# Performance work log

Measured on AMD Instinct MI355X. Metric: run time of the kernel, lower is better.

Reference implementation:

```python
import math
import jax, jax.numpy as jnp
from jax import lax

D_MODEL = 1024
BATCH = 4
SEQ = 8192
DEPTH = 2
DEC_BATCH = 4
DEC_SEQ = 4096

EPS = 1e-6
RG_WIDTH = D_MODEL // 2
RG_BLOCKS = 8
RG_BLOCK_DIM = RG_WIDTH // RG_BLOCKS
RG_CONV_W = 4
RG_C = 8.0
DA_HEADS = 8
DA_HEAD_DIM = 64
DA_WIDTH = DA_HEADS * DA_HEAD_DIM
DILATED_PATTERNS = ((128, 1), (512, 4), (2048, 16))
DA_HALF_STEPS = 64
DA_BLOCK = 64
AB_IN_COLS = 2 * RG_WIDTH + 3 * DA_WIDTH
MLA_HEADS = 16
MLA_Q_RANK = 384
MLA_KV_RANK = 256
MLA_NOPE = 64
MLA_ROPE = 32
MLA_V = 64
MLA_QK = MLA_NOPE + MLA_ROPE
MLA_IN_COLS = MLA_Q_RANK + MLA_KV_RANK + MLA_ROPE
MLA_Q_BLOCK = 128
ROPE_THETA = 10000.0
FFN_HIDDEN = int(math.ceil(8 * D_MODEL / 3 / 256) * 256)
NEG_BIG = -1e30
N_AB = (DEPTH + 1) // 2
N_C = DEPTH // 2


def _rmsnorm(x, g):
    xf = x.astype(jnp.float32)
    y = xf * lax.rsqrt(jnp.mean(xf * xf, axis=-1, keepdims=True) + EPS)
    return (y * g.astype(jnp.float32)).astype(x.dtype)


def _swiglu(h, w_gate, w_up, w_down):
    return (jax.nn.silu(h @ w_gate) * (h @ w_up)) @ w_down


def _depthwise_conv(x, w):
    C = x.shape[-1]
    return lax.conv_general_dilated(
        x, w[:, None, :], window_strides=(1,), padding=[(2, 1)],
        dimension_numbers=("NWC", "WIO", "NWC"), feature_group_count=C)


def _lin_combine(c1, c2):
    a1, b1 = c1
    a2, b2 = c2
    return a1 * a2, a2 * b1 + b2


def _rglru_direction(x, w_a, b_a, w_i, b_i, lam, reverse):
    B, S, C = x.shape
    xb = x.reshape(B, S, RG_BLOCKS, RG_BLOCK_DIM)
    r = jax.nn.sigmoid(jnp.einsum("bshi,hij->bshj", xb, w_a).reshape(B, S, C) + b_a)
    gi = jax.nn.sigmoid(jnp.einsum("bshi,hij->bshj", xb, w_i).reshape(B, S, C) + b_i)
    log_a = -RG_C * r * jax.nn.softplus(-lam.astype(jnp.float32))
    a = jnp.exp(log_a)
    u = jnp.sqrt(-jnp.expm1(2.0 * log_a)) * (gi * x)
    _, h = lax.associative_scan(_lin_combine, (a, u), reverse=reverse, axis=1)
    return h


def _dilated_branch(q, k, v, dil, slopes):
    B, S, H, Dh = q.shape
    L = S // dil
    nb = -(-L // DA_BLOCK)
    Lp = nb * DA_BLOCK

    def to_res(t):
        return t.reshape(B, L, dil, H, Dh).transpose(0, 2, 1, 3, 4)

    qr = jnp.pad(to_res(q), ((0, 0), (0, 0), (0, Lp - L), (0, 0), (0, 0)))
    qr = qr.reshape(B, dil, nb, DA_BLOCK, H, Dh)

    def windows(t):
        tp = jnp.pad(to_res(t), ((0, 0), (0, 0), (DA_BLOCK, Lp - L + DA_BLOCK), (0, 0), (0, 0)))
        tp = tp.reshape(B, dil, nb + 2, DA_BLOCK, H, Dh)
        return jnp.concatenate([tp[:, :, :-2], tp[:, :, 1:-1], tp[:, :, 2:]], axis=3)

    kw = windows(k)
    vw = windows(v)
    s = jnp.einsum("bdnqhc,bdnkhc->bdnhqk", qr, kw,
                   preferred_element_type=jnp.float32) * (1.0 / math.sqrt(Dh))
    qi = jnp.arange(nb)[:, None] * DA_BLOCK + jnp.arange(DA_BLOCK)[None, :]
    kj = jnp.arange(nb)[:, None] * DA_BLOCK - DA_BLOCK + jnp.arange(3 * DA_BLOCK)[None, :]
    rel = kj[:, None, :] - qi[:, :, None]
    valid = (jnp.abs(rel) <= DA_HALF_STEPS) & (kj[:, None, :] >= 0) & (kj[:, None, :] < L)
    dist = (dil * jnp.abs(rel)).astype(jnp.float32)
    bias = -slopes[None, :, None, None] * dist[:, None, :, :]
    s = jnp.where(valid[:, None, :, :], s + bias, NEG_BIG)
    lse = jax.nn.logsumexp(s, axis=-1)
    p = jnp.exp(s - lse[..., None])
    o = jnp.einsum("bdnhqk,bdnkhc->bdnqhc", p, vw.astype(jnp.float32))
    o = o.reshape(B, dil, Lp, H, Dh)[:, :, :L].transpose(0, 2, 1, 3, 4).reshape(B, S, H, Dh)
    lse = lse.transpose(0, 1, 2, 4, 3).reshape(B, dil, Lp, H)[:, :, :L]
    lse = lse.transpose(0, 2, 1, 3).reshape(B, S, H)
    return o, lse


def _alibi_slopes(n):
    return jnp.asarray([2.0 ** (-8.0 * (h + 1) / n) for h in range(n)], dtype=jnp.float32)


def _mixer_ab(h, w_in, conv_w, conv_b, w_a, b_a, w_i, b_i, lam, w_out):
    B, S, _ = h.shape
    proj = h @ w_in
    xr, gate, q, k, v = jnp.split(proj, 5, axis=-1)
    xr = (_depthwise_conv(xr, conv_w) + conv_b).astype(jnp.float32)
    hr = (_rglru_direction(xr, w_a[0], b_a[0], w_i[0], b_i[0], lam[0], False)
          + _rglru_direction(xr, w_a[1], b_a[1], w_i[1], b_i[1], lam[1], True))
    y_rnn = jax.nn.gelu(gate.astype(jnp.float32)) * hr
    q = q.reshape(B, S, DA_HEADS, DA_HEAD_DIM)
    k = k.reshape(B, S, DA_HEADS, DA_HEAD_DIM)
    v = v.reshape(B, S, DA_HEADS, DA_HEAD_DIM)
    slopes = _alibi_slopes(DA_HEADS)
    outs, lses = [], []
    for _, dil in DILATED_PATTERNS:
        o_g, lse_g = _dilated_branch(q, k, v, dil, slopes)
        outs.append(o_g)
        lses.append(lse_g)
    wgt = jax.nn.softmax(jnp.stack(lses, axis=0), axis=0)
    o = jnp.sum(wgt[..., None] * jnp.stack(outs, axis=0), axis=0)
    y = jnp.concatenate([y_rnn, o.reshape(B, S, DA_WIDTH)], axis=-1).astype(h.dtype)
    return y @ w_out


def _rope_tables(S):
    inv_freq = 1.0 / (ROPE_THETA ** (jnp.arange(0, MLA_ROPE, 2, dtype=jnp.float32) / MLA_ROPE))
    ang = jnp.arange(S, dtype=jnp.float32)[:, None] * inv_freq[None, :]
    return jnp.cos(ang), jnp.sin(ang)


def _rope(t, cos, sin):
    t = t.astype(jnp.float32)
    t1, t2 = jnp.split(t, 2, axis=-1)
    c = cos[None, :, None, :]
    s = sin[None, :, None, :]
    return jnp.concatenate([t1 * c - t2 * s, t1 * s + t2 * c], axis=-1)


def _mixer_mla(h, w_in, q_norm, w_qb, kv_norm, w_kvb, w_out, cos, sin):
    B, S, _ = h.shape
    proj = h @ w_in
    cq = proj[..., :MLA_Q_RANK]
    ckv = proj[..., MLA_Q_RANK:MLA_Q_RANK + MLA_KV_RANK]
    k_rope = proj[..., MLA_Q_RANK + MLA_KV_RANK:]
    qh = (_rmsnorm(cq, q_norm) @ w_qb).reshape(B, S, MLA_HEADS, MLA_QK)
    kvh = (_rmsnorm(ckv, kv_norm) @ w_kvb).reshape(B, S, MLA_HEADS, MLA_NOPE + MLA_V)
    q = jnp.concatenate([qh[..., :MLA_NOPE].astype(jnp.float32),
                         _rope(qh[..., MLA_NOPE:], cos, sin)], axis=-1)
    kr = _rope(k_rope[:, :, None, :], cos, sin)
    k = jnp.concatenate([kvh[..., :MLA_NOPE].astype(jnp.float32),
                         jnp.broadcast_to(kr, (B, S, MLA_HEADS, MLA_ROPE))], axis=-1)
    v = kvh[..., MLA_NOPE:].astype(jnp.float32)
    scale = 1.0 / math.sqrt(MLA_QK)
    nq = S // MLA_Q_BLOCK
    qb = q.reshape(B, nq, MLA_Q_BLOCK, MLA_HEADS, MLA_QK).transpose(1, 0, 2, 3, 4)

    def attend(qblk):
        s = jnp.einsum("bqhc,bkhc->bhqk", qblk, k) * scale
        p = jax.nn.softmax(s, axis=-1)
        return jnp.einsum("bhqk,bkhc->bqhc", p, v)

    o = lax.map(attend, qb)
    o = o.transpose(1, 0, 2, 3, 4).reshape(B, S, MLA_HEADS * MLA_V).astype(h.dtype)
    return o @ w_out


def _trunk(x, norm_mix, norm_ffn, norm_final,
           ab_w_in, ab_conv_w, ab_conv_b, rg_w_a, rg_b_a, rg_w_i, rg_b_i, rg_lam, ab_w_out,
           mla_w_in, mla_q_norm, mla_w_qb, mla_kv_norm, mla_w_kvb, mla_w_out,
           ffn_w_gate, ffn_w_up, ffn_w_down):
    S = x.shape[1]
    cos, sin = _rope_tables(S)
    for layer in range(DEPTH):
        h = _rmsnorm(x, norm_mix[layer])
        j = layer // 2
        if layer % 2 == 0:
            y = _mixer_ab(h, ab_w_in[j], ab_conv_w[j], ab_conv_b[j], rg_w_a[j], rg_b_a[j],
                          rg_w_i[j], rg_b_i[j], rg_lam[j], ab_w_out[j])
        else:
            y = _mixer_mla(h, mla_w_in[j], mla_q_norm[j], mla_w_qb[j], mla_kv_norm[j],
                           mla_w_kvb[j], mla_w_out[j], cos, sin)
        x = x + y
        h = _rmsnorm(x, norm_ffn[layer])
        x = x + _swiglu(h, ffn_w_gate[layer], ffn_w_up[layer], ffn_w_down[layer])
    return _rmsnorm(x, norm_final)


def setup_inputs(seed: int = 0) -> dict:
    key = jax.random.key(seed)
    ks = jax.random.split(key, 32)
    f32 = jnp.float32

    def w(k, shape, fan_in, gain=1.0):
        return jax.random.normal(k, shape, f32) * (gain * fan_in ** -0.5)

    def gain(k, shape):
        return 1.0 + 0.02 * jax.random.normal(k, shape, f32)

    def bias(k, shape):
        return 0.02 * jax.random.normal(k, shape, f32)

    a0 = jax.random.uniform(ks[12], (N_AB, 2, RG_WIDTH), f32, 0.9, 0.999)
    return {
        "x_prompt": jax.random.normal(ks[0], (BATCH, SEQ, D_MODEL), f32),
        "x_sample": jax.random.normal(ks[1], (DEC_BATCH, DEC_SEQ, D_MODEL), f32),
        "norm_mix": gain(ks[2], (DEPTH, D_MODEL)),
        "norm_ffn": gain(ks[3], (DEPTH, D_MODEL)),
        "norm_final": gain(ks[4], (D_MODEL,)),
        "ab_w_in": w(ks[5], (N_AB, D_MODEL, AB_IN_COLS), D_MODEL),
        "ab_conv_w": w(ks[6], (N_AB, RG_CONV_W, RG_WIDTH), RG_CONV_W),
        "ab_conv_b": bias(ks[7], (N_AB, RG_WIDTH)),
        "rg_w_a": w(ks[8], (N_AB, 2, RG_BLOCKS, RG_BLOCK_DIM, RG_BLOCK_DIM), RG_BLOCK_DIM),
        "rg_b_a": bias(ks[9], (N_AB, 2, RG_WIDTH)),
        "rg_w_i": w(ks[10], (N_AB, 2, RG_BLOCKS, RG_BLOCK_DIM, RG_BLOCK_DIM), RG_BLOCK_DIM),
        "rg_b_i": bias(ks[11], (N_AB, 2, RG_WIDTH)),
        "rg_lam": jnp.log(a0) - jnp.log1p(-a0),
        "ab_w_out": w(ks[13], (N_AB, RG_WIDTH + DA_WIDTH, D_MODEL), RG_WIDTH + DA_WIDTH, 0.5),
        "mla_w_in": w(ks[14], (N_C, D_MODEL, MLA_IN_COLS), D_MODEL),
        "mla_q_norm": gain(ks[15], (N_C, MLA_Q_RANK)),
        "mla_w_qb": w(ks[16], (N_C, MLA_Q_RANK, MLA_HEADS * MLA_QK), MLA_Q_RANK),
        "mla_kv_norm": gain(ks[17], (N_C, MLA_KV_RANK)),
        "mla_w_kvb": w(ks[18], (N_C, MLA_KV_RANK, MLA_HEADS * (MLA_NOPE + MLA_V)), MLA_KV_RANK),
        "mla_w_out": w(ks[19], (N_C, MLA_HEADS * MLA_V, D_MODEL), MLA_HEADS * MLA_V, 0.5),
        "ffn_w_gate": w(ks[20], (DEPTH, D_MODEL, FFN_HIDDEN), D_MODEL),
        "ffn_w_up": w(ks[21], (DEPTH, D_MODEL, FFN_HIDDEN), D_MODEL),
        "ffn_w_down": w(ks[22], (DEPTH, FFN_HIDDEN, D_MODEL), FFN_HIDDEN, 0.5),
    }


def reference(x_prompt, x_sample, norm_mix, norm_ffn, norm_final,
              ab_w_in, ab_conv_w, ab_conv_b, rg_w_a, rg_b_a, rg_w_i, rg_b_i, rg_lam, ab_w_out,
              mla_w_in, mla_q_norm, mla_w_qb, mla_kv_norm, mla_w_kvb, mla_w_out,
              ffn_w_gate, ffn_w_up, ffn_w_down):
    params = (norm_mix, norm_ffn, norm_final,
              ab_w_in, ab_conv_w, ab_conv_b, rg_w_a, rg_b_a, rg_w_i, rg_b_i, rg_lam, ab_w_out,
              mla_w_in, mla_q_norm, mla_w_qb, mla_kv_norm, mla_w_kvb, mla_w_out,
              ffn_w_gate, ffn_w_up, ffn_w_down)
    y_prompt = _trunk(x_prompt, *params)
    y_sample = _trunk(x_sample, *params)
    return (y_prompt, y_sample)
```

## Files before the change

### kernel.hip

```cpp
#include <hip/hip_runtime.h>
#include <hip/hip_cooperative_groups.h>
#include <cstdint>
#include <cstdio>
namespace cg = cooperative_groups;

#ifndef SINGLE_LAUNCH
#define SINGLE_LAUNCH 1
#endif

typedef unsigned short u16;
typedef short bf16x8 __attribute__((ext_vector_type(8)));
typedef short s16x4 __attribute__((ext_vector_type(4)));
typedef float f32x16 __attribute__((ext_vector_type(16)));
typedef float f32x4 __attribute__((ext_vector_type(4)));
typedef float f32x2 __attribute__((ext_vector_type(2)));
typedef unsigned u32x4 __attribute__((ext_vector_type(4)));
typedef unsigned u32x2 __attribute__((ext_vector_type(2)));
typedef __bf16 bf2_t __attribute__((ext_vector_type(2)));
#define DI __device__ __forceinline__
#define VT ((int)(threadIdx.x & 255))
#define MFMA32(a, b, c) __builtin_amdgcn_mfma_f32_32x32x16_bf16((a), (b), (c), 0, 0, 0)

constexpr int M_TOT = 49152, M_P = 32768, DM = 1024, FH = 2816;
constexpr float LOG2E = 1.4426950408889634f;
// ... 328 lines not shown
    if (wid < 2) {
      const int dir = wid, ch = lane, c = cb * 64 + ch;
      float* Ab = dir == 0 ? A0 : A1; float* Ub = dir == 0 ? U0 : U1;
      if (!FINAL) {
        float h = 0.f, P = 1.f;
#pragma unroll 16
        for (int kk = 0; kk < 64; ++kk) { const int t = dir == 0 ? kk : 63 - kk; const float a = Ab[t * 64 + ch], u = Ub[t * 64 + ch]; h = a * h + u; P *= a; }
        SUM[(size_t)((gc * 2 + dir) * 2 + 0) * 512 + c] = P; SUM[(size_t)((gc * 2 + dir) * 2 + 1) * 512 + c] = h;
      } else {
        float h = CARRY[(size_t)(gc * 2 + dir) * 512 + c];
#pragma unroll 16
        for (int kk = 0; kk < 64; ++kk) { const int t = dir == 0 ? kk : 63 - kk; const float a = Ab[t * 64 + ch], u = Ub[t * 64 + ch]; h = a * h + u; Ub[t * 64 + ch] = h; }
      }
    }
    if (FINAL) {
      __syncthreads();
#pragma unroll
      for (int i = 0; i < 2; ++i) {
        const int c = tid + 256 * i, t = c >> 3, ch8 = c & 7;
        const f32x4 ha = *(const f32x4*)(U0 + t * 64 + ch8 * 8), hb = *(const f32x4*)(U0 + t * 64 + ch8 * 8 + 4);
        const f32x4 hc = *(const f32x4*)(U1 + t * 64 + ch8 * 8), hd = *(const f32x4*)(U1 + t * 64 + ch8 * 8 + 4);
        float hs[8] = {ha[0] + hc[0], ha[1] + hc[1], ha[2] + hc[2], ha[3] + hc[3], hb[0] + hd[0], hb[1] + hd[1], hb[2] + hd[2], hb[3] + hd[3]};
        float yv[8];
#pragma unroll
        for (int j = 0; j < 8; ++j) {
          const unsigned wv = rg[i][j >> 1];
          const float gt = __uint_as_float((j & 1) ? (wv & 0xffff0000u) : (wv << 16));
          const float ge = gt * sigmoidf_(1.5957691216057308f * (gt + 0.044715f * gt * gt * gt));
          yv[j] = ge * hs[j];
        }
        u32x4 o = {pk2(yv[0], yv[1]), pk2(yv[2], yv[3]), pk2(yv[4], yv[5]), pk2(yv[6], yv[7])};
        *(u32x4*)(Y + (size_t)(m0 + t) * 1024 + cb * 64 + ch8 * 8) = o;
      }
    }
#pragma unroll
    for (int i = 0; i < 3; ++i) rr[i] = rrn[i];
#pragma unroll
    for (int i = 0; i < 2; ++i) rg[i] = rgn[i];
  }
}

DI void rg_carry_phase(const Params& p, int bid, int nb) {
  const float* __restrict__ SUM = (const float*)(p.ws + OFF_SUM);
  float* __restrict__ CARRY = (float*)(p.ws + OFF_CARRY);
  for (int idx = bid * 256 + VT; idx < 8192; idx += nb * 256) {
    const int c = idx & 511, dir = (idx >> 9) & 1, seq = idx >> 10;
    const int gc0 = seq < 4 ? seq * 128 : 512 + (seq - 4) * 64, nch = seq < 4 ? 128 : 64;
    float carry = 0.f;
    for (int k0 = 0; k0 < nch; k0 += 8) {
      float P[8], Hh[8];
#pragma unroll
      for (int j = 0; j < 8; ++j) { const int k = k0 + j, gc = dir == 0 ? gc0 + k : gc0 + nch - 1 - k; P[j] = SUM[(size_t)((gc * 2 + dir) * 2 + 0) * 512 + c]; Hh[j] = SUM[(size_t)((gc * 2 + dir) * 2 + 1) * 512 + c]; }
#pragma unroll
      for (int j = 0; j < 8; ++j) { const int k = k0 + j, gc = dir == 0 ? gc0 + k : gc0 + nch - 1 - k; CARRY[(size_t)(gc * 2 + dir) * 512 + c] = carry; carry = P[j] * carry + Hh[j]; }
    }
  }
}

DI void dil_tile_info(int ti, int m0, int& d, int& u0) {
  if (ti < 5) { d = 16; u0 = m0 - 1024 + ti * 512; } else if (ti < 13) { d = 4; u0 = m0 - 256 + (ti - 5) * 128; } else { d = 1; u0 = m0 - 64 + (ti - 13) * 32; }
}
DI void dilated_phase(const Params& p, char* lds, int gw, int nw) {
  const int lane = VT & 63, wid = VT >> 6, r32 = lane & 31, hi = lane >> 5;
  u16* Vl = (u16*)(lds + wid * 6144);
  const unsigned vbase = (unsigned)(uintptr_t)Vl;
  const int li = lane & 15, tq = li >> 2, tp = li & 3, g1 = (lane >> 4) & 1;
  const unsigned trb = vbase + (4 * hi + tq) * 192 + (16 * g1 + 4 * tp) * 2;
  const u16* PROJ = (const u16*)(p.ws + OFF_PROJ);
  u16* Y = (u16*)(p.ws + OFF_Y);
  const int vrow = lane >> 3, vch = lane & 7;
  for (int id = gw; id < 12288; id += nw) {
    const int res = id & 15, h = (id >> 4) & 7, sp = id >> 7;
    const int m0 = sp * 512 + res;
    int seq_lo, S; row_info(sp * 512, seq_lo, S); const int seq_hi = seq_lo + S;
    const int mq = m0 + 16 * r32;
    bf16x8 qf[4];
#pragma unroll
    for (int ks = 0; ks < 4; ++ks) qf[ks] = *(const bf16x8*)(PROJ + (size_t)mq * 2560 + 1024 + h * 64 + ks * 16 + 8 * hi);
    const float slope2 = exp2f(-(float)(h + 1)) * LOG2E;
    const float c1 = 0.125f * LOG2E;
    float m_run = -1e30f, l_run = 0.f; f32x16 o0 = {}, o1 = {};
    const u16* kbase = PROJ + 1536 + h * 64 + 8 * hi;
    const u16* vbaseg = PROJ + 2048 + h * 64 + vch * 8;
    bf16x8 kf[4]; u32x4 vr[4];
    { int d, u0; dil_tile_info(0, m0, d, u0);
      const int ur = min(max(u0 + d * r32, seq_lo), seq_hi - 1);
#pragma unroll
      for (int ks = 0; ks < 4; ++ks) kf[ks] = *(const bf16x8*)(kbase + (size_t)ur * 2560 + ks * 16);
#pragma unroll
      for (int i = 0; i < 4; ++i) { const int uv = min(max(u0 + d * (vrow + 8 * i), seq_lo), seq_hi - 1); vr[i] = *(const u32x4*)(vbaseg + (size_t)uv * 2560); } }
#pragma unroll 1
    for (int ti = 0; ti < 33; ++ti) {
      int d, u0; dil_tile_info(ti, m0, d, u0);
#pragma unroll
      for (int i = 0; i < 4; ++i) *(u32x4*)(Vl + (vrow + 8 * i) * 96 + vch * 8) = vr[i];
      f32x16 pt = {};
#pragma unroll
      for (int ks = 0; ks < 4; ++ks) pt = MFMA32(kf[ks], qf[ks], pt);
      if (ti + 1 < 33) {
        int dn, un; dil_tile_info(ti + 1, m0, dn, un);
        const int ur = min(max(un + dn * r32, seq_lo), seq_hi - 1);
#pragma unroll
        for (int ks = 0; ks < 4; ++ks) kf[ks] = *(const bf16x8*)(kbase + (size_t)ur * 2560 + ks * 16);
#pragma unroll
        for (int i = 0; i < 4; ++i) { const int uv = min(max(un + dn * (vrow + 8 * i), seq_lo), seq_hi - 1); vr[i] = *(const u32x4*)(vbaseg + (size_t)uv * 2560); }
      }
      const s16x4 l00 = tr_read_o<0>(trb), h00 = tr_read_o<8 * 192>(trb), l01 = tr_read_o<64>(trb), h01 = tr_read_o<8 * 192 + 64>(trb);
      const s16x4 l10 = tr_read_o<16 * 192>(trb), h10 = tr_read_o<24 * 192>(trb), l11 = tr_read_o<16 * 192 + 64>(trb), h11 = tr_read_o<24 * 192 + 64>(trb);
      const float fd = (float)d, lim = 64.f * fd;
      const float fdu0 = (float)(u0 - mq + d * 4 * hi);
      const float lo_ = fmaxf((float)(seq_lo - mq), -lim), hi_ = fminf((float)(seq_hi - 1 - mq), lim);
      const float mid = 0.5f * (lo_ + hi_), hw = 0.5f * (hi_ - lo_);
      const float gdu0 = fdu0 - mid;
      float pmax = -INFINITY;
#pragma unroll
      for (int reg = 0; reg < 16; ++reg) {
        const float cf = (float)((reg & 3) + 8 * (reg >> 2));
        const float du = fmaf(fd, cf, fdu0), g = fmaf(fd, cf, gdu0);
        const float tv = (__builtin_fabsf(g) <= hw) ? fmaf(__builtin_fabsf(du), -slope2, pt[reg] * c1) : -INFINITY;
        pt[reg] = tv; pmax = max_nn(pmax, tv);
      }
      pmax = pl32_max(pmax);
      if (__any(pmax > m_run)) {
        const float mn = fmaxf(m_run, pmax), alpha = __builtin_amdgcn_exp2f(m_run - mn);
        m_run = mn; l_run *= alpha;
#pragma unroll
        for (int reg = 0; reg < 16; ++reg) { o0[reg] *= alpha; o1[reg] *= alpha; }
      }
      float ps = 0.f;
#pragma unroll
      for (int reg = 0; reg < 16; ++reg) { pt[reg] = __builtin_amdgcn_exp2f(pt[reg] - m_run); ps += pt[reg]; }
      ps = pl32_sum(ps);
      l_run += ps;
      const bf16x8 pb0 = pack8(pt, 0), pb1 = pack8(pt, 1);
      LGKM0();
      o0 = MFMA32(cat4(l00, h00), pb0, o0); o0 = MFMA32(cat4(l10, h10), pb1, o0);
      o1 = MFMA32(cat4(l01, h01), pb0, o1); o1 = MFMA32(cat4(l11, h11), pb1, o1);
    }
    const float inv = 1.f / l_run;
    u16* yo = Y + (size_t)mq * 1024 + 512 + h * 64 + 4 * hi;
#pragma unroll
    for (int g = 0; g < 4; ++g) {
      u32x2 w0 = {pk2(o0[4 * g] * inv, o0[4 * g + 1] * inv), pk2(o0[4 * g + 2] * inv, o0[4 * g + 3] * inv)};
      u32x2 w1 = {pk2(o1[4 * g] * inv, o1[4 * g + 1] * inv), pk2(o1[4 * g + 2] * inv, o1[4 * g + 3] * inv)};
      *(u32x2*)(yo + 8 * g) = w0; *(u32x2*)(yo + 32 + 8 * g) = w1;
    }
  }
}

DI void mla_norm_phase(const Params& p, int gw, int nw) {
  const int lane = threadIdx.x & 63;
  const u16* P2 = (const u16*)(p.ws + OFF_P2);
  u16* CQN = (u16*)(p.ws + OFF_CQN); u16* CKVN = (u16*)(p.ws + OFF_CKVN); u16* KR = (u16*)(p.ws + OFF_KR);
  const float* ct = (const float*)(p.ws + OFF_COS); const float* st = (const float*)(p.ws + OFF_SIN);
  for (int m = gw; m < M_TOT; m += nw) {
    const u16* src = P2 + (size_t)m * 768;
    float q[6], kv[4]; float sq = 0.f, skv = 0.f;
#pragma unroll
    for (int i = 0; i < 6; ++i) { q[i] = bf2f(src[i * 64 + lane]); sq += q[i] * q[i]; }
#pragma unroll
    for (int i = 0; i < 4; ++i) { kv[i] = bf2f(src[384 + i * 64 + lane]); skv += kv[i] * kv[i]; }
#pragma unroll
    for (int o = 32; o > 0; o >>= 1) { sq += __shfl_xor(sq, o); skv += __shfl_xor(skv, o); }
    const float rq = rsqrtf(sq * (1.f / 384.f) + 1e-6f), rkv = rsqrtf(skv * (1.f / 256.f) + 1e-6f);
#pragma unroll
    for (int i = 0; i < 6; ++i) CQN[(size_t)m * 384 + i * 64 + lane] = f2bf(q[i] * rq * p.q_norm[i * 64 + lane]);
#pragma unroll
    for (int i = 0; i < 4; ++i) CKVN[(size_t)m * 256 + i * 64 + lane] = f2bf(kv[i] * rkv * p.kv_norm[i * 64 + lane]);
    if (lane < 16) {
      const int pos = m < M_P ? (m & 8191) : ((m - M_P) & 4095);
      const float t1 = bf2f(src[640 + lane]), t2 = bf2f(src[656 + lane]);
      const float c = ct[pos * 16 + lane], s = st[pos * 16 + lane];
      KR[(size_t)m * 32 + lane] = f2bf(t1 * c - t2 * s); KR[(size_t)m * 32 + 16 + lane] = f2bf(t1 * s + t2 * c);
    }
  }
}

constexpr int KP = 104, VP = 96;
DI void mla_unit(const Params& p, char* lds, int seqbase, int S, int h, int qb, int half) {
  const int tid = VT, lane = tid & 63, wid = tid >> 6, r32 = lane & 31, hi = lane >> 5;
  u16* Kl = (u16*)lds;
  u16* Vl = (u16*)(lds + 3 * 64 * KP * 2);
  const unsigned vbase = (unsigned)(uintptr_t)Vl;
  const int li = lane & 15, tq = li >> 2, tp = li & 3, g1 = (lane >> 4) & 1;
  const unsigned trb = vbase + (4 * hi + tq) * (VP * 2) + (16 * g1 + 4 * tp) * 2;
  const u16* Q = (const u16*)(p.ws + OFF_Q); const u16* KV = (const u16*)(p.ws + OFF_KV); const u16* KR = (const u16*)(p.ws + OFF_KR);
  u16* O = (u16*)(p.ws + OFF_O);
  const float* ct = (const float*)(p.ws + OFF_COS); const float* st = (const float*)(p.ws + OFF_SIN);
  const int pos = qb * 128 + wid * 32 + r32, qrow = seqbase + pos;
  bf16x8 qf[6];
#pragma unroll
  for (int d0 = 0; d0 < 6; ++d0) qf[d0] = *(const bf16x8*)(Q + (size_t)qrow * 1536 + h * 96 + d0 * 16 + 8 * hi);
  const float C = 0.10206207261596577f * LOG2E;
#pragma unroll
  for (int j = 0; j < 8; ++j) {
    const float c = ct[pos * 16 + 8 * hi + j], s = st[pos * 16 + 8 * hi + j];
    const float t1 = bfs2f(qf[4][j]), t2 = bfs2f(qf[5][j]);
    qf[4][j] = (short)f2bf((t1 * c - t2 * s) * C); qf[5][j] = (short)f2bf((t1 * s + t2 * c) * C);
  }
#pragma unroll
  for (int d0 = 0; d0 < 4; ++d0)
#pragma unroll
    for (int j = 0; j < 8; ++j) qf[d0][j] = (short)f2bf(bfs2f(qf[d0][j]) * C);
  const u16* ksrc[3]; int kdst[3];
#pragma unroll
  for (int i = 0; i < 3; ++i) {
    const int idx = tid + 256 * i, row = idx / 12, c = idx - row * 12;
    ksrc[i] = c < 8 ? KV + (size_t)(seqbase + row) * 2048 + h * 128 + c * 8 : KR + (size_t)(seqbase + row) * 32 + (c - 8) * 8;
    kdst[i] = row * KP + c * 8;
  }
  const int kstride[3] = {0, 0, 0}; (void)kstride;
  const int vrow = tid >> 3, vc = tid & 7;
  const u16* vsrc = KV + (size_t)(seqbase + vrow) * 2048 + h * 128 + 64 + vc * 8;
  const int vdst = vrow * VP + vc * 8;
  size_t kadv[3];
#pragma unroll
  for (int i = 0; i < 3; ++i) { const int idx = tid + 256 * i, row = idx / 12, c = idx - row * 12; (void)row; kadv[i] = c < 8 ? (size_t)64 * 2048 : (size_t)64 * 32; }
  float l_run = 0.f; f32x16 o0 = {}, o1 = {}, negm = {};
  const int nkt = S >> 6;
  u32x4 rk[3], rv[2];
#define MLA_GLOAD(T) do { _Pragma("unroll") for (int i = 0; i < 3; ++i) rk[i] = *(const u32x4*)(ksrc[i] + (size_t)(T) * kadv[i]); \
    rv[0] = *(const u32x4*)(vsrc + (size_t)(T) * 64 * 2048); rv[1] = *(const u32x4*)(vsrc + (size_t)(T) * 64 * 2048 + (size_t)32 * 2048); } while (0)
#define MLA_LSTORE(B) do { u16* kd = Kl + (B) * 64 * KP; u16* vd = Vl + (B) * 64 * VP; _Pragma("unroll") for (int i = 0; i < 3; ++i) *(u32x4*)(kd + kdst[i]) = rk[i]; \
    *(u32x4*)(vd + vdst) = rv[0]; *(u32x4*)(vd + vdst + 32 * VP) = rv[1]; } while (0)
  MLA_GLOAD(0); MLA_LSTORE(0);
  MLA_GLOAD(1); MLA_LSTORE(1);
  __syncthreads();
  int cur = 0, nx2 = 2;
#pragma unroll 1
  for (int kt = 0; kt < nkt; ++kt) {
    if (kt + 2 < nkt) MLA_GLOAD(kt + 2);
    const u16* kl = Kl + cur * 64 * KP + r32 * KP + 8 * hi;
    f32x16 p0, p1;
    { const bf16x8 k0 = *(const bf16x8*)(kl), k1 = *(const bf16x8*)(kl + 32 * KP);
      p0 = MFMA32(k0, qf[0], negm); p1 = MFMA32(k1, qf[0], negm); }
#pragma unroll
    for (int d0 = 1; d0 < 6; ++d0) {
      const bf16x8 k0 = *(const bf16x8*)(kl + d0 * 16), k1 = *(const bf16x8*)(kl + 32 * KP + d0 * 16);
      p0 = MFMA32(k0, qf[d0], p0); p1 = MFMA32(k1, qf[d0], p1);
    }
    const unsigned tb = trb + cur * (64 * VP * 2);
    constexpr int R8 = 8 * VP * 2;
    const s16x4 a0 = tr_read_o<0>(tb), b0 = tr_read_o<R8>(tb), a1 = tr_read_o<2 * R8>(tb), b1 = tr_read_o<3 * R8>(tb);
    const s16x4 a2 = tr_read_o<4 * R8>(tb), b2 = tr_read_o<5 * R8>(tb), a3 = tr_read_o<6 * R8>(tb), b3 = tr_read_o<7 * R8>(tb);
    const s16x4 c0 = tr_read_o<64>(tb), d0_ = tr_read_o<R8 + 64>(tb), c1 = tr_read_o<2 * R8 + 64>(tb), d1 = tr_read_o<3 * R8 + 64>(tb);
    const s16x4 c2 = tr_read_o<4 * R8 + 64>(tb), d2 = tr_read_o<5 * R8 + 64>(tb), c3 = tr_read_o<6 * R8 + 64>(tb), d3 = tr_read_o<7 * R8 + 64>(tb);
    if (half == 1) __syncthreads();
    float pmax = max_nn(p0[0], p1[0]);
#pragma unroll
    for (int r = 1; r < 16; ++r) pmax = max_nn(pmax, max_nn(p0[r], p1[r]));
    pmax = pl32_max(pmax);
    if (kt == 0 || __any(pmax > 8.f)) {
      const float delta = kt == 0 ? pmax : fmaxf(pmax, 0.f);
      const float alpha = kt == 0 ? 1.f : __builtin_amdgcn_exp2f(-delta);
#pragma unroll
      for (int r = 0; r < 16; ++r) { negm[r] -= delta; p0[r] -= delta; p1[r] -= delta; o0[r] *= alpha; o1[r] *= alpha; }
      l_run *= alpha;
    }
    float ps = 0.f;
#pragma unroll
    for (int r = 0; r < 16; ++r) { p0[r] = __builtin_amdgcn_exp2f(p0[r]); p1[r] = __builtin_amdgcn_exp2f(p1[r]); ps += p0[r] + p1[r]; }
    ps = pl32_sum(ps);
    l_run += ps;
    const bf16x8 pb0 = pack8(p0, 0), pb1 = pack8(p0, 1), pb2 = pack8(p1, 0), pb3 = pack8(p1, 1);
    LGKM0();
    o0 = MFMA32(cat4(a0, b0), pb0, o0); o1 = MFMA32(cat4(c0, d0_), pb0, o1);
    o0 = MFMA32(cat4(a1, b1), pb1, o0); o1 = MFMA32(cat4(c1, d1), pb1, o1);
    o0 = MFMA32(cat4(a2, b2), pb2, o0); o1 = MFMA32(cat4(c2, d2), pb2, o1);
    o0 = MFMA32(cat4(a3, b3), pb3, o0); o1 = MFMA32(cat4(c3, d3), pb3, o1);
    if (half == 0) __syncthreads();
    if (kt + 2 < nkt) MLA_LSTORE(nx2);
    cur = cur == 2 ? 0 : cur + 1; nx2 = nx2 == 2 ? 0 : nx2 + 1;
  }
  __syncthreads();
#undef MLA_GLOAD
#undef MLA_LSTORE
  const float inv = 1.f / l_run;
  u16* oo = O + (size_t)qrow * 1024 + h * 64 + 4 * hi;
#pragma unroll
  for (int g = 0; g < 4; ++g) {
    u32x2 w0 = {pk2(o0[4 * g] * inv, o0[4 * g + 1] * inv), pk2(o0[4 * g + 2] * inv, o0[4 * g + 3] * inv)};
    u32x2 w1 = {pk2(o1[4 * g] * inv, o1[4 * g + 1] * inv), pk2(o1[4 * g + 2] * inv, o1[4 * g + 3] * inv)};
    *(u32x2*)(oo + 8 * g) = w0; *(u32x2*)(oo + 32 + 8 * g) = w1;
  }
}

DI void mla_attn_phase(const Params& p, char* lds, int xcd, int j, int nper, int half) {
  for (int lu0 = j; lu0 - j < 8 * 64; lu0 += nper) { const int lu = lu0 < 8 * 64 ? lu0 : 8 * 64 - 1; const int bh = (lu >> 6) * 8 + xcd, qb = lu & 63; mla_unit(p, lds, (bh >> 4) * 8192, 8192, bh & 15, qb, half); }
  for (int lu0 = j; lu0 - j < 8 * 32; lu0 += nper) { const int lu = lu0 < 8 * 32 ? lu0 : 8 * 32 - 1; const int bh = (lu >> 5) * 8 + xcd, qb = lu & 31; mla_unit(p, lds, M_P + (bh >> 4) * 4096, 4096, bh & 15, qb, half); }
}

#define XB_TMO      128
#define XB_XCNT(j)  (256  + 64 * (j))
#define XB_XSUB(j)  (1280 + 64 * (j))
#define XB_XGEN(j)  (2304 + 64 * (j))
#define XB_TOP      3328
#define XB_TOPGEN   3392
#define XCD_BAR_WORDS 3456
#define XB_SPIN_CAP (1u << 20)
#define LAS __attribute__((address_space(3)))
DI unsigned xb_ld(unsigned* p) { return __hip_atomic_load(p, __ATOMIC_RELAXED, __HIP_MEMORY_SCOPE_AGENT); }
DI unsigned xb_add(unsigned* p, unsigned v) { return __hip_atomic_fetch_add(p, v, __ATOMIC_RELAXED, __HIP_MEMORY_SCOPE_AGENT); }
DI unsigned xb_xcc_id() { return (unsigned)__builtin_amdgcn_s_getreg((3 << 11) | 20) & 0xFu; }
#define XB_SPIN(cond, bar) do { unsigned _sp = 0; while (cond) { __builtin_amdgcn_s_sleep(1); \
    if ((++_sp & 255u) == 0u) { if (xb_ld(&(bar)[XB_TMO])) break; if (_sp > XB_SPIN_CAP) { atomicAdd(&(bar)[XB_TMO], 1u); break; } } } } while (0)
struct XcdBarrier { unsigned* bar; unsigned x; volatile LAS unsigned* st; };
DI XcdBarrier xcd_barrier_post(unsigned* bar, volatile LAS unsigned* st) {
  XcdBarrier b; b.bar = bar; b.x = xb_xcc_id(); b.st = st;
  if (threadIdx.x == 0) (void)xb_add(&bar[XB_XCNT(b.x)], 1u);
  return b;
}
DI void xcd_barrier_complete(unsigned* bar, unsigned x, unsigned& nloc, unsigned& nx) {
  const unsigned G = gridDim.x * gridDim.y * gridDim.z;
  unsigned sum, cnt, mine, sp = 0u;
  for (;;) {
    sum = 0u; cnt = 0u; mine = 0u;
#pragma unroll
    for (unsigned j = 0; j < 16; ++j) { const unsigned c = xb_ld(&bar[XB_XCNT(j)]); sum += c; cnt += (c > 0u) ? 1u : 0u; mine = (j == x) ? c : mine; }
    if (sum == G) break;
    __builtin_amdgcn_s_sleep(1);
    if ((++sp & 255u) == 0u) { if (xb_ld(&bar[XB_TMO])) break; if (sp > XB_SPIN_CAP) { atomicAdd(&bar[XB_TMO], 1u); break; } }
  }
  nloc = mine > 0u ? mine : 1u; nx = cnt > 0u ? cnt : 1u;
}
DI void xcd_barrier(const XcdBarrier& b) {
  asm volatile("s_waitcnt vmcnt(0)" ::: "memory");
  __syncthreads();
  if (threadIdx.x == 0) {
    unsigned* bar = b.bar;
    __builtin_amdgcn_s_waitcnt(0);
    unsigned nloc = b.st[0], nx = b.st[1];
    if (nloc == 0u) { xcd_barrier_complete(bar, b.x, nloc, nx); b.st[0] = nloc; b.st[1] = nx; }
    const unsigned old = xb_add(&bar[XB_XSUB(b.x)], 1u);
    const unsigned gen = old / nloc;
    if (old + 1u == (gen + 1u) * nloc) {
      __builtin_amdgcn_fence(__ATOMIC_RELEASE, "agent");
      asm volatile("s_waitcnt vmcnt(0)" ::: "memory");
      const unsigned og = xb_add(&bar[XB_TOP], 1u);
      const unsigned tg = og / nx;
      if (og + 1u == (tg + 1u) * nx) xb_add(&bar[XB_TOPGEN], 1u);
      else XB_SPIN(xb_ld(&bar[XB_TOPGEN]) == tg, bar);
      __builtin_amdgcn_fence(__ATOMIC_ACQUIRE, "agent");
      xb_add(&bar[XB_XGEN(b.x)], 1u);
      asm volatile("s_waitcnt vmcnt(0)" ::: "memory");
    } else {
      XB_SPIN(xb_ld(&bar[XB_XGEN(b.x)]) == gen, bar);
      __builtin_amdgcn_fence(__ATOMIC_ACQUIRE, "agent");
      asm volatile("s_waitcnt vmcnt(0)" ::: "memory");
    }
  }
  __syncthreads();
}

constexpr int N_PHASES = 19;
constexpr int HALF_LDS = 76800;
constexpr int LDS_BYTES = 2 * HALF_LDS;
__global__ void __launch_bounds__(512, 2) mega(Params p, int ph_lo, int ph_hi) {
  __shared__ __attribute__((aligned(16))) char lds_all[LDS_BYTES];
  const int rbid = blockIdx.x, rnb = gridDim.x;
  const int half = __builtin_amdgcn_readfirstlane((int)(threadIdx.x >> 8));
  const int bid = rbid * 2 + half, nb = rnb * 2;
  char* lds = lds_all + half * HALF_LDS;
  const int gw = bid * 4 + __builtin_amdgcn_readfirstlane(VT >> 6), nw = nb * 4;
  char* ws = p.ws;
  float* out1 = p.out + (size_t)M_P * DM;
  __shared__ uint4 xb_words;
  if (threadIdx.x == 0) xb_words = make_uint4(0u, 0u, 0u, 0u);
  __syncthreads();
  XcdBarrier xb; xb.bar = (unsigned*)(ws + OFF_BAR); xb.x = 0; xb.st = (volatile LAS unsigned*)&xb_words;
  if (ph_hi - ph_lo > 1) xb = xcd_barrier_post((unsigned*)(ws + OFF_BAR), (volatile LAS unsigned*)&xb_words);
  if (ph_lo < 0) cg::this_grid().sync();
#ifndef DUP_MASK
#define DUP_MASK 0
#endif
#define PHASE(k, ...) do { if (ph_lo <= (k) && (k) < ph_hi) { __VA_ARGS__ if ((DUP_MASK >> (k)) & 1) { xcd_barrier(xb); __VA_ARGS__ } } if (ph_lo <= (k) && (k) + 1 < ph_hi) xcd_barrier(xb); } while (0)
  PHASE(0, prep_phase(p, lds, bid, nb););
  PHASE(1, gemm_phase<EPI_BF16>((const u16*)(ws + OFF_H), 1024, (const u16*)(ws + WT_ABIN), 1024, 2560, (u16*)(ws + OFF_PROJ), 2560, nullptr, nullptr, nullptr, lds_all, rbid, rnb););
  PHASE(2, rg_phase<false>(p, lds, bid, nb); __syncthreads(); dilated_phase(p, lds, gw, nw););
  PHASE(3, rg_carry_phase(p, bid, nb););
  PHASE(4, rg_phase<true>(p, lds, bid, nb););
  PHASE(5, gemm_phase<EPI_RESID>((const u16*)(ws + OFF_Y), 1024, (const u16*)(ws + WT_ABOUT), 1024, 1024, nullptr, 0, p.xin0, p.xin1, p.out, lds_all, rbid, rnb););
  PHASE(6, rmsnorm_phase(p.out, out1, p.norm_ffn, (u16*)(ws + OFF_H), nullptr, gw, nw););
  PHASE(7, gemm_phase<EPI_SWIGLU>((const u16*)(ws + OFF_H), 1024, (const u16*)(ws + WT_GU0), 1024, 5632, (u16*)(ws + OFF_ACT), FH, nullptr, nullptr, nullptr, lds_all, rbid, rnb););
  PHASE(8, gemm_phase<EPI_RESID>((const u16*)(ws + OFF_ACT), FH, (const u16*)(ws + WT_DOWN0), FH, 1024, nullptr, 0, p.out, out1, p.out, lds_all, rbid, rnb););
  PHASE(9, rmsnorm_phase(p.out, out1, p.norm_mix + 1024, (u16*)(ws + OFF_H), nullptr, gw, nw););
  PHASE(10, gemm_phase<EPI_BF16>((const u16*)(ws + OFF_H), 1024, (const u16*)(ws + WT_MLAIN), 1024, 768, (u16*)(ws + OFF_P2), 768, nullptr, nullptr, nullptr, lds_all, rbid, rnb););
  PHASE(11, mla_norm_phase(p, gw, nw););
  PHASE(12, gemm_phase<EPI_BF16>((const u16*)(ws + OFF_CQN), 384, (const u16*)(ws + WT_QB), 384, 1536, (u16*)(ws + OFF_Q), 1536, nullptr, nullptr, nullptr, lds_all, rbid, rnb); gemm_phase<EPI_BF16>((const u16*)(ws + OFF_CKVN), 256, (const u16*)(ws + WT_KVB), 256, 2048, (u16*)(ws + OFF_KV), 2048, nullptr, nullptr, nullptr, lds_all, rbid, rnb););
  PHASE(13, mla_attn_phase(p, lds, rbid & 7, (rbid >> 3) * 2 + half, (rnb >> 3) * 2, half););
  PHASE(14, gemm_phase<EPI_RESID>((const u16*)(ws + OFF_O), 1024, (const u16*)(ws + WT_MLAOUT), 1024, 1024, nullptr, 0, p.out, out1, p.out, lds_all, rbid, rnb););
  PHASE(15, rmsnorm_phase(p.out, out1, p.norm_ffn + 1024, (u16*)(ws + OFF_H), nullptr, gw, nw););
  PHASE(16, gemm_phase<EPI_SWIGLU>((const u16*)(ws + OFF_H), 1024, (const u16*)(ws + WT_GU1), 1024, 5632, (u16*)(ws + OFF_ACT), FH, nullptr, nullptr, nullptr, lds_all, rbid, rnb););
  PHASE(17, gemm_phase<EPI_RESID>((const u16*)(ws + OFF_ACT), FH, (const u16*)(ws + WT_DOWN1), FH, 1024, nullptr, 0, p.out, out1, p.out, lds_all, rbid, rnb););
  PHASE(18, rmsnorm_phase(p.out, out1, p.norm_final, nullptr, p.out, gw, nw););
#undef PHASE
}

extern "C" void kernel_launch(void* const* d_in, const int* in_sizes, int n_in, void* d_out, int out_size, void* d_ws, size_t ws_size, hipStream_t stream) {
  static int grid_blocks = 0;
  if (!grid_blocks) {
    int dev = 0, cus = 0, per_cu = 0;
    hipGetDevice(&dev);
    hipDeviceGetAttribute(&cus, hipDeviceAttributeMultiprocessorCount, dev);
    hipOccupancyMaxActiveBlocksPerMultiprocessor(&per_cu, mega, 512, 0);
    if (per_cu > 1) per_cu = 1;
    if (per_cu < 1) per_cu = 1;
    grid_blocks = cus * per_cu;
  }
  if (n_in != 23 || ws_size < WS_NEED) { fprintf(stderr, "kernel_launch: bad inputs n_in=%d ws=%zu\n", n_in, ws_size); return; }
  Params p{};
  p.xin0 = (const float*)d_in[0]; p.xin1 = (const float*)d_in[1];
  p.norm_mix = (const float*)d_in[2]; p.norm_ffn = (const float*)d_in[3]; p.norm_final = (const float*)d_in[4];
  p.ab_w_in = (const float*)d_in[5]; p.conv_w = (const float*)d_in[6]; p.conv_b = (const float*)d_in[7];
  p.w_a = (const float*)d_in[8]; p.b_a = (const float*)d_in[9]; p.w_i = (const float*)d_in[10]; p.b_i = (const float*)d_in[11];
  p.lam = (const float*)d_in[12]; p.ab_w_out = (const float*)d_in[13];
  p.mla_w_in = (const float*)d_in[14]; p.q_norm = (const float*)d_in[15]; p.w_qb = (const float*)d_in[16]; p.kv_norm = (const float*)d_in[17];
  p.w_kvb = (const float*)d_in[18]; p.mla_w_out = (const float*)d_in[19];
  p.w_gate = (const float*)d_in[20]; p.w_up = (const float*)d_in[21]; p.w_down = (const float*)d_in[22];
  p.out = (float*)d_out; p.ws = (char*)d_ws;
#if SINGLE_LAUNCH
  hipMemsetAsync((char*)d_ws + OFF_BAR, 0, XCD_BAR_WORDS * 4, stream);
  int lo = 0, hi = N_PHASES;
  void* args[] = {&p, &lo, &hi};
  hipError_t e = hipLaunchCooperativeKernel((void*)mega, dim3(grid_blocks), dim3(512), args, 0, stream);
  if (e != hipSuccess) fprintf(stderr, "cooperative launch failed: %s (grid %d)\n", hipGetErrorString(e), grid_blocks);
#else
  for (int ph = 0; ph < N_PHASES; ++ph) hipLaunchKernelGGL(mega, dim3(grid_blocks), dim3(512), 0, stream, p, ph, ph + 1);
#endif
}
```

Measured before the change: 6.657 ms.

## Merge MLA half-blocks into one 512-thread unit, deepen dilated prefetch, vectorize MLA norm

```diff
diff --git a/kernel.hip b/kernel.hip
--- a/kernel.hip
+++ b/kernel.hip
@@ -434,61 +434,58 @@
     float m_run = -1e30f, l_run = 0.f; f32x16 o0 = {}, o1 = {};
     const u16* kbase = PROJ + 1536 + h * 64 + 8 * hi;
     const u16* vbaseg = PROJ + 2048 + h * 64 + vch * 8;
-    bf16x8 kf[4]; u32x4 vr[4];
-    { int d, u0; dil_tile_info(0, m0, d, u0);
-      const int ur = min(max(u0 + d * r32, seq_lo), seq_hi - 1);
-#pragma unroll
-      for (int ks = 0; ks < 4; ++ks) kf[ks] = *(const bf16x8*)(kbase + (size_t)ur * 2560 + ks * 16);
-#pragma unroll
-      for (int i = 0; i < 4; ++i) { const int uv = min(max(u0 + d * (vrow + 8 * i), seq_lo), seq_hi - 1); vr[i] = *(const u32x4*)(vbaseg + (size_t)uv * 2560); } }
+    bf16x8 kfA[4], kfB[4]; u32x4 vrA[4], vrB[4];
+#define DIL_LOAD(KF, VR, TIV) do { int d_, u_; dil_tile_info((TIV), m0, d_, u_); \
+      const int ur_ = min(max(u_ + d_ * r32, seq_lo), seq_hi - 1); \
+      _Pragma("unroll") for (int ks = 0; ks < 4; ++ks) KF[ks] = *(const bf16x8*)(kbase + (size_t)ur_ * 2560 + ks * 16); \
+      _Pragma("unroll") for (int i = 0; i < 4; ++i) { const int uv_ = min(max(u_ + d_ * (vrow + 8 * i), seq_lo), seq_hi - 1); VR[i] = *(const u32x4*)(vbaseg + (size_t)uv_ * 2560); } } while (0)
+#define DIL_TILE(KF, VR, TIV) do { const int ti = (TIV); \
+      int d, u0; dil_tile_info(ti, m0, d, u0); \
+      _Pragma("unroll") \
+      for (int i = 0; i < 4; ++i) *(u32x4*)(Vl + (vrow + 8 * i) * 96 + vch * 8) = VR[i]; \
+      f32x16 pt = {}; \
+      _Pragma("unroll") \
+      for (int ks = 0; ks < 4; ++ks) pt = MFMA32(KF[ks], qf[ks], pt); \
+      if (ti + 2 < 33) DIL_LOAD(KF, VR, ti + 2);     \
+      const s16x4 l00 = tr_read_o<0>(trb), h00 = tr_read_o<8 * 192>(trb), l01 = tr_read_o<64>(trb), h01 = tr_read_o<8 * 192 + 64>(trb); \
+      const s16x4 l10 = tr_read_o<16 * 192>(trb), h10 = tr_read_o<24 * 192>(trb), l11 = tr_read_o<16 * 192 + 64>(trb), h11 = tr_read_o<24 * 192 + 64>(trb); \
+      const float fd = (float)d, lim = 64.f * fd; \
+      const float fdu0 = (float)(u0 - mq + d * 4 * hi); \
+      const float lo_ = fmaxf((float)(seq_lo - mq), -lim), hi_ = fminf((float)(seq_hi - 1 - mq), lim); \
+      const float mid = 0.5f * (lo_ + hi_), hw = 0.5f * (hi_ - lo_); \
+      const float gdu0 = fdu0 - mid; \
+      float pmax = -INFINITY; \
+      _Pragma("unroll") \
+      for (int reg = 0; reg < 16; ++reg) { \
+        const float cf = (float)((reg & 3) + 8 * (reg >> 2)); \
+        const float du = fmaf(fd, cf, fdu0), g = fmaf(fd, cf, gdu0); \
+        const float tv = (__builtin_fabsf(g) <= hw) ? fmaf(__builtin_fabsf(du), -slope2, pt[reg] * c1) : -INFINITY; \
+        pt[reg] = tv; pmax = max_nn(pmax, tv); \
+      } \
+      pmax = pl32_max(pmax); \
+      if (__any(pmax > m_run)) { \
+        const float mn = fmaxf(m_run, pmax), alpha = __builtin_amdgcn_exp2f(m_run - mn); \
+        m_run = mn; l_run *= alpha; \
+      _Pragma("unroll") \
+        for (int reg = 0; reg < 16; ++reg) { o0[reg] *= alpha; o1[reg] *= alpha; } \
+      } \
+      float ps = 0.f; \
+      _Pragma("unroll") \
+      for (int reg = 0; reg < 16; ++reg) { pt[reg] = __builtin_amdgcn_exp2f(pt[reg] - m_run); ps += pt[reg]; } \
+      ps = pl32_sum(ps); \
+      l_run += ps; \
+      const bf16x8 pb0 = pack8(pt, 0), pb1 = pack8(pt, 1); \
+      LGKM0(); \
+      o0 = MFMA32(cat4(l00, h00), pb0, o0); o0 = MFMA32(cat4(l10, h10), pb1, o0); \
+      o1 = MFMA32(cat4(l01, h01), pb0, o1); o1 = MFMA32(cat4(l11, h11), pb1, o1); \
+    } while (0)
+    DIL_LOAD(kfA, vrA, 0);
+    DIL_LOAD(kfB, vrB, 1);
 #pragma unroll 1
-    for (int ti = 0; ti < 33; ++ti) {
-      int d, u0; dil_tile_info(ti, m0, d, u0);
-#pragma unroll
-      for (int i = 0; i < 4; ++i) *(u32x4*)(Vl + (vrow + 8 * i) * 96 + vch * 8) = vr[i];
-      f32x16 pt = {};
-#pragma unroll
-      for (int ks = 0; ks < 4; ++ks) pt = MFMA32(kf[ks], qf[ks], pt);
-      if (ti + 1 < 33) {
-        int dn, un; dil_tile_info(ti + 1, m0, dn, un);
-        const int ur = min(max(un + dn * r32, seq_lo), seq_hi - 1);
-#pragma unroll
-        for (int ks = 0; ks < 4; ++ks) kf[ks] = *(const bf16x8*)(kbase + (size_t)ur * 2560 + ks * 16);
-#pragma unroll
-        for (int i = 0; i < 4; ++i) { const int uv = min(max(un + dn * (vrow + 8 * i), seq_lo), seq_hi - 1); vr[i] = *(const u32x4*)(vbaseg + (size_t)uv * 2560); }
-      }
-      const s16x4 l00 = tr_read_o<0>(trb), h00 = tr_read_o<8 * 192>(trb), l01 = tr_read_o<64>(trb), h01 = tr_read_o<8 * 192 + 64>(trb);
-      const s16x4 l10 = tr_read_o<16 * 192>(trb), h10 = tr_read_o<24 * 192>(trb), l11 = tr_read_o<16 * 192 + 64>(trb), h11 = tr_read_o<24 * 192 + 64>(trb);
-      const float fd = (float)d, lim = 64.f * fd;
-      const float fdu0 = (float)(u0 - mq + d * 4 * hi);
-      const float lo_ = fmaxf((float)(seq_lo - mq), -lim), hi_ = fminf((float)(seq_hi - 1 - mq), lim);
-      const float mid = 0.5f * (lo_ + hi_), hw = 0.5f * (hi_ - lo_);
-      const float gdu0 = fdu0 - mid;
-      float pmax = -INFINITY;
-#pragma unroll
-      for (int reg = 0; reg < 16; ++reg) {
-        const float cf = (float)((reg & 3) + 8 * (reg >> 2));
-        const float du = fmaf(fd, cf, fdu0), g = fmaf(fd, cf, gdu0);
-        const float tv = (__builtin_fabsf(g) <= hw) ? fmaf(__builtin_fabsf(du), -slope2, pt[reg] * c1) : -INFINITY;
-        pt[reg] = tv; pmax = max_nn(pmax, tv);
-      }
-      pmax = pl32_max(pmax);
-      if (__any(pmax > m_run)) {
-        const float mn = fmaxf(m_run, pmax), alpha = __builtin_amdgcn_exp2f(m_run - mn);
-        m_run = mn; l_run *= alpha;
-#pragma unroll
-        for (int reg = 0; reg < 16; ++reg) { o0[reg] *= alpha; o1[reg] *= alpha; }
-      }
-      float ps = 0.f;
-#pragma unroll
-      for (int reg = 0; reg < 16; ++reg) { pt[reg] = __builtin_amdgcn_exp2f(pt[reg] - m_run); ps += pt[reg]; }
-      ps = pl32_sum(ps);
-      l_run += ps;
-      const bf16x8 pb0 = pack8(pt, 0), pb1 = pack8(pt, 1);
-      LGKM0();
-      o0 = MFMA32(cat4(l00, h00), pb0, o0); o0 = MFMA32(cat4(l10, h10), pb1, o0);
-      o1 = MFMA32(cat4(l01, h01), pb0, o1); o1 = MFMA32(cat4(l11, h11), pb1, o1);
-    }
+    for (int tp2 = 0; tp2 < 32; tp2 += 2) { DIL_TILE(kfA, vrA, tp2); DIL_TILE(kfB, vrB, tp2 + 1); }
+    DIL_TILE(kfA, vrA, 32);
+#undef DIL_LOAD
+#undef DIL_TILE
     const float inv = 1.f / l_run;
     u16* yo = Y + (size_t)mq * 1024 + 512 + h * 64 + 4 * hi;
 #pragma unroll
@@ -505,20 +502,30 @@
   const u16* P2 = (const u16*)(p.ws + OFF_P2);
   u16* CQN = (u16*)(p.ws + OFF_CQN); u16* CKVN = (u16*)(p.ws + OFF_CKVN); u16* KR = (u16*)(p.ws + OFF_KR);
   const float* ct = (const float*)(p.ws + OFF_COS); const float* st = (const float*)(p.ws + OFF_SIN);
+  float gq[6], gkv[4];
+#pragma unroll
+  for (int i = 0; i < 6; ++i) gq[i] = p.q_norm[6 * lane + i];
+#pragma unroll
+  for (int i = 0; i < 4; ++i) gkv[i] = p.kv_norm[4 * lane + i];
   for (int m = gw; m < M_TOT; m += nw) {
     const u16* src = P2 + (size_t)m * 768;
-    float q[6], kv[4]; float sq = 0.f, skv = 0.f;
-#pragma unroll
-    for (int i = 0; i < 6; ++i) { q[i] = bf2f(src[i * 64 + lane]); sq += q[i] * q[i]; }
-#pragma unroll
-    for (int i = 0; i < 4; ++i) { kv[i] = bf2f(src[384 + i * 64 + lane]); skv += kv[i] * kv[i]; }
+    const unsigned* s32 = (const unsigned*)src;
+    const unsigned w0 = s32[3 * lane], w1 = s32[3 * lane + 1], w2 = s32[3 * lane + 2];
+    const u32x2 wk = *(const u32x2*)(src + 384 + 4 * lane);
+    float q[6] = {__uint_as_float(w0 << 16), __uint_as_float(w0 & 0xffff0000u), __uint_as_float(w1 << 16), __uint_as_float(w1 & 0xffff0000u), __uint_as_float(w2 << 16), __uint_as_float(w2 & 0xffff0000u)};
+    float kv[4] = {__uint_as_float(wk[0] << 16), __uint_as_float(wk[0] & 0xffff0000u), __uint_as_float(wk[1] << 16), __uint_as_float(wk[1] & 0xffff0000u)};
+    float sq = 0.f, skv = 0.f;
+#pragma unroll
+    for (int i = 0; i < 6; ++i) sq += q[i] * q[i];
+#pragma unroll
+    for (int i = 0; i < 4; ++i) skv += kv[i] * kv[i];
 #pragma unroll
     for (int o = 32; o > 0; o >>= 1) { sq += __shfl_xor(sq, o); skv += __shfl_xor(skv, o); }
     const float rq = rsqrtf(sq * (1.f / 384.f) + 1e-6f), rkv = rsqrtf(skv * (1.f / 256.f) + 1e-6f);
-#pragma unroll
-    for (int i = 0; i < 6; ++i) CQN[(size_t)m * 384 + i * 64 + lane] = f2bf(q[i] * rq * p.q_norm[i * 64 + lane]);
-#pragma unroll
-    for (int i = 0; i < 4; ++i) CKVN[(size_t)m * 256 + i * 64 + lane] = f2bf(kv[i] * rkv * p.kv_norm[i * 64 + lane]);
+    unsigned* dq = (unsigned*)(CQN + (size_t)m * 384) + 3 * lane;
+    dq[0] = pk2(q[0] * rq * gq[0], q[1] * rq * gq[1]); dq[1] = pk2(q[2] * rq * gq[2], q[3] * rq * gq[3]); dq[2] = pk2(q[4] * rq * gq[4], q[5] * rq * gq[5]);
+    u32x2 ok = {pk2(kv[0] * rkv * gkv[0], kv[1] * rkv * gkv[1]), pk2(kv[2] * rkv * gkv[2], kv[3] * rkv * gkv[3])};
+    *(u32x2*)(CKVN + (size_t)m * 256 + 4 * lane) = ok;
     if (lane < 16) {
       const int pos = m < M_P ? (m & 8191) : ((m - M_P) & 4095);
       const float t1 = bf2f(src[640 + lane]), t2 = bf2f(src[656 + lane]);
@@ -529,8 +536,8 @@
 }
 
 constexpr int KP = 104, VP = 96;
-DI void mla_unit(const Params& p, char* lds, int seqbase, int S, int h, int qb, int half) {
-  const int tid = VT, lane = tid & 63, wid = tid >> 6, r32 = lane & 31, hi = lane >> 5;
+DI void mla_unit(const Params& p, char* lds, int seqbase, int S, int h, int qb) {
+  const int tid = threadIdx.x, lane = tid & 63, wid = tid >> 6, r32 = lane & 31, hi = lane >> 5;
   u16* Kl = (u16*)lds;
   u16* Vl = (u16*)(lds + 3 * 64 * KP * 2);
   const unsigned vbase = (unsigned)(uintptr_t)Vl;
@@ -539,7 +546,7 @@
   const u16* Q = (const u16*)(p.ws + OFF_Q); const u16* KV = (const u16*)(p.ws + OFF_KV); const u16* KR = (const u16*)(p.ws + OFF_KR);
   u16* O = (u16*)(p.ws + OFF_O);
   const float* ct = (const float*)(p.ws + OFF_COS); const float* st = (const float*)(p.ws + OFF_SIN);
-  const int pos = qb * 128 + wid * 32 + r32, qrow = seqbase + pos;
+  const int pos = qb * 256 + wid * 32 + r32, qrow = seqbase + pos;
   bf16x8 qf[6];
 #pragma unroll
   for (int d0 = 0; d0 < 6; ++d0) qf[d0] = *(const bf16x8*)(Q + (size_t)qrow * 1536 + h * 96 + d0 * 16 + 8 * hi);
@@ -554,27 +561,18 @@
   for (int d0 = 0; d0 < 4; ++d0)
 #pragma unroll
     for (int j = 0; j < 8; ++j) qf[d0][j] = (short)f2bf(bfs2f(qf[d0][j]) * C);
-  const u16* ksrc[3]; int kdst[3];
-#pragma unroll
-  for (int i = 0; i < 3; ++i) {
-    const int idx = tid + 256 * i, row = idx / 12, c = idx - row * 12;
-    ksrc[i] = c < 8 ? KV + (size_t)(seqbase + row) * 2048 + h * 128 + c * 8 : KR + (size_t)(seqbase + row) * 32 + (c - 8) * 8;
-    kdst[i] = row * KP + c * 8;
-  }
-  const int kstride[3] = {0, 0, 0}; (void)kstride;
-  const int vrow = tid >> 3, vc = tid & 7;
-  const u16* vsrc = KV + (size_t)(seqbase + vrow) * 2048 + h * 128 + 64 + vc * 8;
-  const int vdst = vrow * VP + vc * 8;
-  size_t kadv[3];
-#pragma unroll
-  for (int i = 0; i < 3; ++i) { const int idx = tid + 256 * i, row = idx / 12, c = idx - row * 12; (void)row; kadv[i] = c < 8 ? (size_t)64 * 2048 : (size_t)64 * 32; }
+  const int srow = tid >> 3, sc = tid & 7, rrow = (tid >> 2) & 63, rc = tid & 3;
+  const bool kr_on = tid < 256;
+  const u16* kvsrc = KV + (size_t)(seqbase + srow) * 2048 + h * 128 + sc * 8;
+  const u16* krsrc = KR + (size_t)(seqbase + rrow) * 32 + rc * 8;
+  const int kdst0 = srow * KP + sc * 8, kdst2 = rrow * KP + 64 + rc * 8, vdst = srow * VP + sc * 8;
   float l_run = 0.f; f32x16 o0 = {}, o1 = {}, negm = {};
   const int nkt = S >> 6;
-  u32x4 rk[3], rv[2];
-#define MLA_GLOAD(T) do { _Pragma("unroll") for (int i = 0; i < 3; ++i) rk[i] = *(const u32x4*)(ksrc[i] + (size_t)(T) * kadv[i]); \
-    rv[0] = *(const u32x4*)(vsrc + (size_t)(T) * 64 * 2048); rv[1] = *(const u32x4*)(vsrc + (size_t)(T) * 64 * 2048 + (size_t)32 * 2048); } while (0)
-#define MLA_LSTORE(B) do { u16* kd = Kl + (B) * 64 * KP; u16* vd = Vl + (B) * 64 * VP; _Pragma("unroll") for (int i = 0; i < 3; ++i) *(u32x4*)(kd + kdst[i]) = rk[i]; \
-    *(u32x4*)(vd + vdst) = rv[0]; *(u32x4*)(vd + vdst + 32 * VP) = rv[1]; } while (0)
+  u32x4 rkn, rkr, rvv;
+#define MLA_GLOAD(T) do { rkn = *(const u32x4*)(kvsrc + (size_t)(T) * 64 * 2048); rvv = *(const u32x4*)(kvsrc + (size_t)(T) * 64 * 2048 + 64); \
+    if (kr_on) rkr = *(const u32x4*)(krsrc + (size_t)(T) * 64 * 32); } while (0)
+#define MLA_LSTORE(B) do { u16* kd = Kl + (B) * 64 * KP; u16* vd = Vl + (B) * 64 * VP; *(u32x4*)(kd + kdst0) = rkn; *(u32x4*)(vd + vdst) = rvv; \
+    if (kr_on) *(u32x4*)(kd + kdst2) = rkr; } while (0)
   MLA_GLOAD(0); MLA_LSTORE(0);
   MLA_GLOAD(1); MLA_LSTORE(1);
   __syncthreads();
@@ -597,7 +595,6 @@
     const s16x4 a2 = tr_read_o<4 * R8>(tb), b2 = tr_read_o<5 * R8>(tb), a3 = tr_read_o<6 * R8>(tb), b3 = tr_read_o<7 * R8>(tb);
     const s16x4 c0 = tr_read_o<64>(tb), d0_ = tr_read_o<R8 + 64>(tb), c1 = tr_read_o<2 * R8 + 64>(tb), d1 = tr_read_o<3 * R8 + 64>(tb);
     const s16x4 c2 = tr_read_o<4 * R8 + 64>(tb), d2 = tr_read_o<5 * R8 + 64>(tb), c3 = tr_read_o<6 * R8 + 64>(tb), d3 = tr_read_o<7 * R8 + 64>(tb);
-    if (half == 1) __syncthreads();
     float pmax = max_nn(p0[0], p1[0]);
 #pragma unroll
     for (int r = 1; r < 16; ++r) pmax = max_nn(pmax, max_nn(p0[r], p1[r]));
@@ -620,7 +617,7 @@
     o0 = MFMA32(cat4(a1, b1), pb1, o0); o1 = MFMA32(cat4(c1, d1), pb1, o1);
     o0 = MFMA32(cat4(a2, b2), pb2, o0); o1 = MFMA32(cat4(c2, d2), pb2, o1);
     o0 = MFMA32(cat4(a3, b3), pb3, o0); o1 = MFMA32(cat4(c3, d3), pb3, o1);
-    if (half == 0) __syncthreads();
+    __syncthreads();
     if (kt + 2 < nkt) MLA_LSTORE(nx2);
     cur = cur == 2 ? 0 : cur + 1; nx2 = nx2 == 2 ? 0 : nx2 + 1;
   }
@@ -637,9 +634,9 @@
   }
 }
 
-DI void mla_attn_phase(const Params& p, char* lds, int xcd, int j, int nper, int half) {
-  for (int lu0 = j; lu0 - j < 8 * 64; lu0 += nper) { const int lu = lu0 < 8 * 64 ? lu0 : 8 * 64 - 1; const int bh = (lu >> 6) * 8 + xcd, qb = lu & 63; mla_unit(p, lds, (bh >> 4) * 8192, 8192, bh & 15, qb, half); }
-  for (int lu0 = j; lu0 - j < 8 * 32; lu0 += nper) { const int lu = lu0 < 8 * 32 ? lu0 : 8 * 32 - 1; const int bh = (lu >> 5) * 8 + xcd, qb = lu & 31; mla_unit(p, lds, M_P + (bh >> 4) * 4096, 4096, bh & 15, qb, half); }
+DI void mla_attn_phase(const Params& p, char* lds, int xcd, int j, int nper) {
+  for (int lu0 = j; lu0 - j < 8 * 32; lu0 += nper) { const int lu = lu0 < 8 * 32 ? lu0 : 8 * 32 - 1; const int bh = (lu >> 5) * 8 + xcd, qb = lu & 31; mla_unit(p, lds, (bh >> 4) * 8192, 8192, bh & 15, qb); }
+  for (int lu0 = j; lu0 - j < 8 * 16; lu0 += nper) { const int lu = lu0 < 8 * 16 ? lu0 : 8 * 16 - 1; const int bh = (lu >> 4) * 8 + xcd, qb = lu & 15; mla_unit(p, lds, M_P + (bh >> 4) * 4096, 4096, bh & 15, qb); }
 }
 
 #define XB_TMO      128
@@ -739,7 +736,7 @@
   PHASE(10, gemm_phase<EPI_BF16>((const u16*)(ws + OFF_H), 1024, (const u16*)(ws + WT_MLAIN), 1024, 768, (u16*)(ws + OFF_P2), 768, nullptr, nullptr, nullptr, lds_all, rbid, rnb););
   PHASE(11, mla_norm_phase(p, gw, nw););
   PHASE(12, gemm_phase<EPI_BF16>((const u16*)(ws + OFF_CQN), 384, (const u16*)(ws + WT_QB), 384, 1536, (u16*)(ws + OFF_Q), 1536, nullptr, nullptr, nullptr, lds_all, rbid, rnb); gemm_phase<EPI_BF16>((const u16*)(ws + OFF_CKVN), 256, (const u16*)(ws + WT_KVB), 256, 2048, (u16*)(ws + OFF_KV), 2048, nullptr, nullptr, nullptr, lds_all, rbid, rnb););
-  PHASE(13, mla_attn_phase(p, lds, rbid & 7, (rbid >> 3) * 2 + half, (rnb >> 3) * 2, half););
+  PHASE(13, mla_attn_phase(p, lds_all, rbid & 7, rbid >> 3, rnb >> 3););
   PHASE(14, gemm_phase<EPI_RESID>((const u16*)(ws + OFF_O), 1024, (const u16*)(ws + WT_MLAOUT), 1024, 1024, nullptr, 0, p.out, out1, p.out, lds_all, rbid, rnb););
   PHASE(15, rmsnorm_phase(p.out, out1, p.norm_ffn + 1024, (u16*)(ws + OFF_H), nullptr, gw, nw););
   PHASE(16, gemm_phase<EPI_SWIGLU>((const u16*)(ws + OFF_H), 1024, (const u16*)(ws + WT_GU1), 1024, 5632, (u16*)(ws + OFF_ACT), FH, nullptr, nullptr, nullptr, lds_all, rbid, rnb););
```

New measurement: 6.650 ms. About the same (-0.1%).
